# Optimization experiments

Hardware: AMD Instinct MI355X
Metric: run time of the kernel (lower is better)

## Reference

```python
"""Hybrid decoder layer with parallel head groups (Hymba-style), adaLN-conditioned.

Inputs:  x (BATCH, SEQ, D_MODEL) residual stream, c (BATCH, D_MODEL) per-sequence conditioning,
         plus per-layer parameters stacked on a leading DEPTH axis.
Output:  (BATCH, SEQ, D_MODEL).

Per layer:
  mixer sub-layer : adaLN(RMSNorm(x)) -> one combined input projection whose columns are split into
                    [MoBA q | k | v | RG-LRU x-branch | RG-LRU gate-branch];
                    head group A: width-4 causal depthwise conv -> RG-LRU (associative scan) * gelu(gate)
                    head group B: QK-normed NoPE block-sparse attention with learned top-3 block choice
                    each group RMS-normalised, concatenated, one output projection, adaLN gate, residual.
  channel sub-layer: adaLN(RMSNorm(x)) -> up-projection -> width-3 causal depthwise conv -> SiLU-gated
                    product -> down-projection, adaLN gate, residual.
"""
import jax, jax.numpy as jnp
from jax import lax

D_MODEL = 1024
BATCH = 4
SEQ = 8192
DEPTH = 1

ATTN_HEADS = 8
HEAD_DIM = 64
ATTN_WIDTH = ATTN_HEADS * HEAD_DIM
MOBA_BLOCK = 256
MOBA_TOPK = 3
Q_CHUNK = 32
LRU_WIDTH = D_MODEL - ATTN_WIDTH
LRU_HEADS = 8
LRU_HEAD_DIM = LRU_WIDTH // LRU_HEADS
LRU_CONV = 4
LRU_C = 8.0
N_IN = 3 * ATTN_WIDTH + 2 * LRU_WIDTH
D_FF = 2816
FFN_CONV = 3
N_MOD = 6
EPS = 1e-6


def rmsnorm(x, g):
    xf = x.astype(jnp.float32)
    y = xf * lax.rsqrt(jnp.mean(xf * xf, axis=-1, keepdims=True) + EPS)
    return (y * g.astype(jnp.float32)).astype(x.dtype)


def causal_dwconv(x, w, b):
    K = w.shape[0]
    S = x.shape[1]
    xp = jnp.pad(x, ((0, 0), (K - 1, 0), (0, 0)))
    y = xp[:, 0:S] * w[0]
    for j in range(1, K):
        y = y + xp[:, j:j + S] * w[j]
    return y + b


def rg_lru(xb, w_a, b_a, w_x, b_x, lam):
    B, S, _ = xb.shape
    xh = xb.reshape(B, S, LRU_HEADS, LRU_HEAD_DIM)
    r = jax.nn.sigmoid(jnp.einsum('bshi,hij->bshj', xh, w_a).reshape(B, S, LRU_WIDTH) + b_a)
    i = jax.nn.sigmoid(jnp.einsum('bshi,hij->bshj', xh, w_x).reshape(B, S, LRU_WIDTH) + b_x)
    log_a = -LRU_C * r.astype(jnp.float32) * jax.nn.softplus(-lam.astype(jnp.float32))
    a = jnp.exp(log_a)
    u = jnp.sqrt(-jnp.expm1(2.0 * log_a)) * (i * xb).astype(jnp.float32)

    def combine(left, right):
        a1, b1 = left
        a2, b2 = right
        return a1 * a2, a2 * b1 + b2

    _, h = lax.associative_scan(combine, (a, u), axis=1)
    return h.astype(xb.dtype)


def moba_attention(q, k, v):
    B, S, H, Dh = q.shape
    nb = -(-S // MOBA_BLOCK)
    s_pad = nb * MOBA_BLOCK
    pad = ((0, 0), (0, s_pad - S), (0, 0), (0, 0))
    q, k, v = [jnp.pad(t, pad).transpose(0, 2, 1, 3) for t in (q, k, v)]
    k_blk = k.reshape(B, H, nb, MOBA_BLOCK, Dh)
    v_blk = v.reshape(B, H, nb, MOBA_BLOCK, Dh)
    k_mean = jnp.mean(k_blk.astype(jnp.float32), axis=3)
    gate = jnp.einsum('bhsd,bhnd->bhsn', q.astype(jnp.float32), k_mean)
    q_blk_id = jnp.arange(s_pad) // MOBA_BLOCK
    past = jnp.arange(nb)[None, :] < q_blk_id[:, None]
    gate = jnp.where(past, gate, -jnp.inf)
    n_sel = min(MOBA_TOPK, nb)
    top_v, top_i = lax.top_k(gate, n_sel)
    sel_valid = jnp.isfinite(top_v)
    own = jnp.broadcast_to(q_blk_id[None, None, :, None], (B, H, s_pad, 1)).astype(top_i.dtype)
    blk_idx = jnp.concatenate([top_i, own], axis=-1)
    blk_valid = jnp.concatenate([sel_valid, jnp.ones(own.shape, dtype=bool)], axis=-1)

    nc = s_pad // Q_CHUNK

    def to_chunks(t):
        return jnp.moveaxis(t.reshape(B, H, nc, Q_CHUNK, *t.shape[3:]), 2, 0)

    bi = jnp.arange(B)[:, None, None, None]
    hi = jnp.arange(H)[None, :, None, None]
    offs = jnp.arange(MOBA_BLOCK)
    scale = Dh ** -0.5

    def chunk_attn(args):
        c_idx, qc, idx, valid = args
        kg = k_blk[bi, hi, idx]
        vg = v_blk[bi, hi, idx]
        s = jnp.einsum('bhqd,bhqnkd->bhqnk', qc, kg).astype(jnp.float32) * scale
        q_pos = c_idx * Q_CHUNK + jnp.arange(Q_CHUNK)
        k_pos = idx[..., None] * MOBA_BLOCK + offs
        mask = valid[..., None] & (k_pos <= q_pos[:, None, None])
        s = jnp.where(mask, s, -jnp.inf)
        p = jax.nn.softmax(s.reshape(B, H, Q_CHUNK, -1), axis=-1).reshape(s.shape)
        return jnp.einsum('bhqnk,bhqnkd->bhqd', p.astype(vg.dtype), vg)

    out = lax.map(chunk_attn, (jnp.arange(nc), to_chunks(q), to_chunks(blk_idx), to_chunks(blk_valid)))
    out = jnp.moveaxis(out, 0, 2).reshape(B, H, s_pad, Dh)[:, :, :S]
    return out.transpose(0, 2, 1, 3).reshape(B, S, H * Dh)


def setup_inputs(seed: int = 0) -> dict:
    key = jax.random.key(seed)
    ks = jax.random.split(key, 24)
    f32 = jnp.float32
    nrm = lambda k, shape, s: jax.random.normal(k, shape, f32) * s
    gain = lambda k, shape: 1.0 + 0.02 * jax.random.normal(k, shape, f32)
    u = jax.random.uniform(ks[14], (DEPTH, LRU_WIDTH), f32, 0.9, 0.999)
    a_base = u ** (1.0 / LRU_C)
    lru_lambda = jnp.log(a_base) - jnp.log1p(-a_base)
    return {
        "x": jax.random.normal(ks[0], (BATCH, SEQ, D_MODEL), f32),
        "c": jax.random.normal(ks[1], (BATCH, D_MODEL), f32),
        "w_ada": nrm(ks[2], (DEPTH, D_MODEL, N_MOD * D_MODEL), 0.5 * D_MODEL ** -0.5),
        "b_ada": nrm(ks[3], (DEPTH, N_MOD * D_MODEL), 0.02),
        "norm1_g": gain(ks[4], (DEPTH, D_MODEL)),
        "w_in": nrm(ks[5], (DEPTH, D_MODEL, N_IN), D_MODEL ** -0.5),
        "q_norm_g": gain(ks[6], (DEPTH, HEAD_DIM)),
        "k_norm_g": gain(ks[7], (DEPTH, HEAD_DIM)),
        "lru_conv_w": nrm(ks[8], (DEPTH, LRU_CONV, LRU_WIDTH), LRU_CONV ** -0.5),
        "lru_conv_b": nrm(ks[9], (DEPTH, LRU_WIDTH), 0.02),
        "lru_wa": nrm(ks[10], (DEPTH, LRU_HEADS, LRU_HEAD_DIM, LRU_HEAD_DIM), LRU_HEAD_DIM ** -0.5),
        "lru_ba": nrm(ks[11], (DEPTH, LRU_WIDTH), 0.02),
        "lru_wx": nrm(ks[12], (DEPTH, LRU_HEADS, LRU_HEAD_DIM, LRU_HEAD_DIM), LRU_HEAD_DIM ** -0.5),
        "lru_bx": nrm(ks[13], (DEPTH, LRU_WIDTH), 0.02),
        "lru_lambda": lru_lambda,
        "lru_out_g": gain(ks[15], (DEPTH, LRU_WIDTH)),
        "attn_out_g": gain(ks[16], (DEPTH, ATTN_WIDTH)),
        "w_out": nrm(ks[17], (DEPTH, D_MODEL, D_MODEL), D_MODEL ** -0.5),
        "norm2_g": gain(ks[18], (DEPTH, D_MODEL)),
        "w_up": nrm(ks[19], (DEPTH, D_MODEL, 2 * D_FF), D_MODEL ** -0.5),
        "ffn_conv_w": nrm(ks[20], (DEPTH, FFN_CONV, 2 * D_FF), FFN_CONV ** -0.5),
        "ffn_conv_b": nrm(ks[21], (DEPTH, 2 * D_FF), 0.02),
        "w_down": nrm(ks[22], (DEPTH, D_FF, D_MODEL), D_FF ** -0.5),
    }


def reference(x, c, w_ada, b_ada, norm1_g, w_in, q_norm_g, k_norm_g, lru_conv_w, lru_conv_b,
              lru_wa, lru_ba, lru_wx, lru_bx, lru_lambda, lru_out_g, attn_out_g, w_out,
              norm2_g, w_up, ffn_conv_w, ffn_conv_b, w_down):
    B, S, D = x.shape
    for l in range(DEPTH):
        mod = (c @ w_ada[l] + b_ada[l])[:, None, :]
        sh1, sc1, g1, sh2, sc2, g2 = jnp.split(mod, N_MOD, axis=-1)

        h = rmsnorm(x, norm1_g[l]) * (1.0 + sc1) + sh1
        z = h @ w_in[l]
        q, k, v, xr, gr = jnp.split(
            z, [ATTN_WIDTH, 2 * ATTN_WIDTH, 3 * ATTN_WIDTH, 3 * ATTN_WIDTH + LRU_WIDTH], axis=-1)
        q = rmsnorm(q.reshape(B, S, ATTN_HEADS, HEAD_DIM), q_norm_g[l])
        k = rmsnorm(k.reshape(B, S, ATTN_HEADS, HEAD_DIM), k_norm_g[l])
        v = v.reshape(B, S, ATTN_HEADS, HEAD_DIM)
        attn = moba_attention(q, k, v)
        xr = causal_dwconv(xr, lru_conv_w[l], lru_conv_b[l])
        lru = rg_lru(xr, lru_wa[l], lru_ba[l], lru_wx[l], lru_bx[l], lru_lambda[l]) * jax.nn.gelu(gr)
        mix = jnp.concatenate([rmsnorm(lru, lru_out_g[l]), rmsnorm(attn, attn_out_g[l])], axis=-1)
        x = x + g1 * (mix @ w_out[l])

        h2 = rmsnorm(x, norm2_g[l]) * (1.0 + sc2) + sh2
        up = causal_dwconv(h2 @ w_up[l], ffn_conv_w[l], ffn_conv_b[l])
        gate, val = jnp.split(up, 2, axis=-1)
        x = x + g2 * ((jax.nn.silu(gate) * val) @ w_down[l])
    return x
```

## Files before the change

kernel.hip:

```cpp
#include <hip/hip_runtime.h>
#include <cstdio>
#include <cstdint>

#define GAS __attribute__((address_space(1)))
#define LAS __attribute__((address_space(3)))
typedef unsigned short u16;
typedef short s16x8 __attribute__((ext_vector_type(8)));
typedef _Float16 f16x8 __attribute__((ext_vector_type(8)));
typedef __bf16 bf16x8_t __attribute__((ext_vector_type(8)));
typedef float f32x2 __attribute__((ext_vector_type(2)));
typedef float f32x4 __attribute__((ext_vector_type(4)));
typedef float f32x16 __attribute__((ext_vector_type(16)));
typedef unsigned u32x4 __attribute__((ext_vector_type(4)));
typedef unsigned u32x2 __attribute__((ext_vector_type(2)));
typedef GAS unsigned gu32;
#define RLX_AGENT __ATOMIC_RELAXED, __HIP_MEMORY_SCOPE_AGENT

constexpr int D_MODEL = 1024, BATCH = 4, SEQ = 8192, M_TOK = BATCH * SEQ;
constexpr int N_IN = 2560, D_FF = 2816, N_UP = 2 * D_FF, N_MOD = 6 * D_MODEL;
constexpr int NHEAD = 8, HD = 64, AW = 512, NBLK = 32, BLK = 256;
constexpr float EPS = 1e-6f;
constexpr float LOG2E = 1.4426950408889634f;

__device__ __forceinline__ unsigned cvt_pk_bf16(float lo, float hi) { unsigned r; asm volatile("v_cvt_pk_bf16_f32 %0, %1, %2" : "=v"(r) : "v"(lo), "v"(hi)); return r; }
// ... 245 lines not shown
#pragma unroll
                    for (int n = 0; n < 2; ++n)
#pragma unroll
                        for (int i = 0; i < 4; ++i) { float v = cs[bj][n][i]; v += __shfl_xor(v, 1); v += __shfl_xor(v, 2); v += __shfl_xor(v, 4); v += __shfl_xor(v, 8);
                            if (fr == 0) atomicAdd(KM + (((size_t)(b * NBLK + blk) * NHEAD + head) * HD + 32 * bj + 8 * fq + 4 * n + i), v); }
            }
        } else if (type == 2) {
            const int hip = (fr >> 2) & 1, ep = 4 * (fr >> 3) + (fr & 3);
#pragma unroll
            for (int ai = 0; ai < 2; ++ai)
#pragma unroll
                for (int m = 0; m < 4; ++m) { const int kw = ai * HALF + wr * 64 + m * 16 + fr;
#pragma unroll
                    for (int bj = 0; bj < 2; ++bj)
#pragma unroll
                        for (int n = 0; n < 2; ++n) { const f32x4 x = acc[ai][bj][m][n]; const unsigned w0 = cvt_pk_bf16(x[0], x[1]), w1 = cvt_pk_bf16(x[2], x[3]);
                            u16* dst = VT + ((size_t)bh * NBLK + blk) * (BLK * HD) + (((((kw >> 5) * 2 + ((kw >> 4) & 1)) * 2 + bj) * 2 + hip) * 32 + 8 * fq + 4 * n) * 8 + ep;
                            dst[0] = (u16)(w0 & 0xffffu); dst[8] = (u16)(w0 >> 16); dst[16] = (u16)(w1 & 0xffffu); dst[24] = (u16)(w1 >> 16); } }
        } else {
            u16* O = type == 3 ? XR : GG;
#pragma unroll
            for (int ai = 0; ai < 2; ++ai)
#pragma unroll
                for (int m = 0; m < 4; ++m) { const int tok = tok0 + ai * HALF + m * 16; u16* rowp = O + (size_t)tok * AW + head * HD + 8 * fq;
#pragma unroll
                    for (int bj = 0; bj < 2; ++bj) { f32x4 v0 = acc[ai][bj][m][0], v1 = acc[ai][bj][m][1];
                        if (type == 4) {
#pragma unroll
                            for (int i = 0; i < 4; ++i) { v0[i] = gelu_tanh(v0[i]); v1[i] = gelu_tanh(v1[i]); } }
                        u32x4 w; w.x = cvt_pk_bf16(v0[0], v0[1]); w.y = cvt_pk_bf16(v0[2], v0[3]); w.z = cvt_pk_bf16(v1[0], v1[1]); w.w = cvt_pk_bf16(v1[2], v1[3]);
                        *(u32x4*)(rowp + 32 * bj) = w; } }
        }
    }
};

__device__ __forceinline__ float dpp_f(float old, float x, int ctrl) {
    return 0.f; }
#define DPPF(old, x, ctrl) __builtin_bit_cast(float, __builtin_amdgcn_update_dpp(__builtin_bit_cast(int, (float)(old)), __builtin_bit_cast(int, (float)(x)), (ctrl), 0xf, 0xf, false))
struct EpiFFN {
    static constexpr bool PERM = true, MIDK = false;
    u16* ACT; float* RAW; const float* cw; const float* CB2; LAS float* XB; const float* SSQX; const float* BIAS2;
    __device__ __forceinline__ void operator()(const f32x4 (&acc)[2][2][4][2], const Unit& u, int wr, int wc, int fr_, int fq_) const {
        int fr = fr_, fq = fq_; asm volatile("" : "+v"(fr), "+v"(fq));
        const int f0 = u.pn * 128 + wc * 32 + 8 * fq;
        const int b = (u.pm * BM) / SEQ;
        LAS float* R2S = XB + 2048;
        { const int t = (wr * 4 + wc) * 64 + fq * 16 + fr;
          if (t < 256) { const size_t row = (size_t)u.pm * BM + t;
              const f32x4 s0 = *(const f32x4*)(SSQX + row * 16), s1 = *(const f32x4*)(SSQX + row * 16 + 4), s2 = *(const f32x4*)(SSQX + row * 16 + 8), s3 = *(const f32x4*)(SSQX + row * 16 + 12);
              const float ss = (((s0[0] + s0[1]) + (s0[2] + s0[3])) + ((s1[0] + s1[1]) + (s1[2] + s1[3]))) + (((s2[0] + s2[1]) + (s2[2] + s2[3])) + ((s3[0] + s3[1]) + (s3[2] + s3[3])));
              R2S[t] = 1.0f / sqrtf(ss * (1.0f / D_MODEL) + EPS); } }
        asm volatile("s_waitcnt lgkmcnt(0)" ::: "memory"); __builtin_amdgcn_s_barrier(); asm volatile("" ::: "memory");
#define R2(ai, m) (R2S[(ai) * HALF + wr * 64 + (m) * 16 + fr])
#define BBP(kc, bj, n) (*(const f32x4*)(BIAS2 + ((size_t)(kc) * BATCH + b) * N_UP + (bj) * D_FF + f0 + 4 * (n)))
// ... 254 lines not shown
    __device__ __forceinline__ const float* k_norm_g() const { return pa->in[7]; }
    __device__ __forceinline__ const float* lru_conv_w() const { return pa->in[8]; }
    __device__ __forceinline__ const float* lru_conv_b() const { return pa->in[9]; }
    __device__ __forceinline__ const float* lru_wa() const { return pa->in[10]; }
    __device__ __forceinline__ const float* lru_ba() const { return pa->in[11]; }
    __device__ __forceinline__ const float* lru_wx() const { return pa->in[12]; }
    __device__ __forceinline__ const float* lru_bx() const { return pa->in[13]; }
    __device__ __forceinline__ const float* lru_lambda() const { return pa->in[14]; }
    __device__ __forceinline__ const float* lru_out_g() const { return pa->in[15]; }
    __device__ __forceinline__ const float* attn_out_g() const { return pa->in[16]; }
    __device__ __forceinline__ const float* w_out() const { return pa->in[17]; }
    __device__ __forceinline__ const float* norm2_g() const { return pa->in[18]; }
    __device__ __forceinline__ const float* w_up() const { return pa->in[19]; }
    __device__ __forceinline__ const float* ffn_conv_w() const { return pa->in[20]; }
    __device__ __forceinline__ const float* ffn_conv_b() const { return pa->in[21]; }
    __device__ __forceinline__ const float* w_down() const { return pa->in[22]; }
    float* out; unsigned char* ws;
};
#define LDS_WAIT() asm volatile("s_waitcnt lgkmcnt(0)" ::: "memory")

template <int MODE>
__device__ __forceinline__ void p0_transpose_item(const float* W, int K, int N, u16* WT, LAS float* scr, int item, int lane, const float* kscale = nullptr) {
    const int nblk = N / 32, kb = item / nblk, nb = item % nblk, k0 = 64 * kb, n0 = 32 * nb;
#pragma unroll 8
    for (int i = 0; i < 32; ++i) { const int kk = 2 * i + (lane >> 5); float w = W[(size_t)(k0 + kk) * N + n0 + (lane & 31)]; if (MODE == 3) w *= kscale[k0 + kk]; scr[kk * 33 + (lane & 31)] = w; }
    LDS_WAIT(); asm volatile("" ::: "memory");
    const int c = lane & 7;
#pragma unroll
    for (int j = 0; j < 4; ++j) { const int n = (lane >> 3) + 8 * j; const LAS float* s = scr + (8 * c) * 33 + n;
        u32x4 o;
        if (MODE == 1) { o.x = cvt_pk_f16(s[0 * 33], s[1 * 33]); o.y = cvt_pk_f16(s[2 * 33], s[3 * 33]); o.z = cvt_pk_f16(s[4 * 33], s[5 * 33]); o.w = cvt_pk_f16(s[6 * 33], s[7 * 33]); }
        else { o.x = cvt_pk_bf16(s[0 * 33], s[1 * 33]); o.y = cvt_pk_bf16(s[2 * 33], s[3 * 33]); o.z = cvt_pk_bf16(s[4 * 33], s[5 * 33]); o.w = cvt_pk_bf16(s[6 * 33], s[7 * 33]); }
        int nn = n0 + n;
        if (MODE == 1) nn = (nn & ~255) + 128 * ((nn >> 5) & 1) + 32 * ((nn >> 6) & 3) + (nn & 31);
        if (MODE == 2) { const int bj = nn >= D_FF ? 1 : 0, f = nn - bj * D_FF; nn = 256 * (f >> 7) + 128 * bj + (f & 127); }
        *(GAS u32x4*)(WT + (size_t)nn * K + k0 + 8 * c) = o; }
    LDS_WAIT(); asm volatile("" ::: "memory");
}
__device__ __forceinline__ void p0_prologue(Frame& F) {
    unsigned char* wsp = F.ws; asm volatile("" : "+s"(wsp));
    LAS float* cl = (LAS float*)(F.lds + CLDS_OFF);
    for (int i = F.tid; i < BATCH * D_MODEL; i += NT) cl[i] = F.c()[i];
    __syncthreads();
    LAS float* scr = (LAS float*)(F.lds + F.wave * 16384);
    const int gw = F.wave * F.G + F.vcu, NGW = F.G * NWAVES;
    constexpr int I_MOD = N_MOD / 64;
    constexpr int I_IN = (D_MODEL / 64) * (N_IN / 32), I_O = (D_MODEL / 64) * (D_MODEL / 32), I_DN = (D_FF / 64) * (D_MODEL / 32), I_L = 8 * 2;
    constexpr int NITEMS = I_MOD + I_IN + I_O + I_DN + 2 * I_L;
    u16* WinT = (u16*)(wsp + WS_WIN); u16* WoT = (u16*)(wsp + WS_WO); u16* WdT = (u16*)(wsp + WS_WDN);
    u16* WaT = (u16*)(wsp + WS_WA); u16* WxT = (u16*)(wsp + WS_WX);
    float* MOD = (float*)(wsp + WS_MOD);
    for (int it = gw; it < NITEMS; it += NGW) {
        int r = it;
        if (r < I_MOD) {
            const int col = r * 64 + F.lane; float a0 = 0.f, a1 = 0.f, a2 = 0.f, a3 = 0.f;
            const float* wp = F.w_ada() + col;
#pragma unroll 8
            for (int k = 0; k < D_MODEL; ++k) { const float w = wp[(size_t)k * N_MOD];
                a0 += cl[k] * w; a1 += cl[D_MODEL + k] * w; a2 += cl[2 * D_MODEL + k] * w; a3 += cl[3 * D_MODEL + k] * w; }
            const float bb = F.b_ada()[col];
            MOD[col] = a0 + bb; MOD[N_MOD + col] = a1 + bb; MOD[2 * N_MOD + col] = a2 + bb; MOD[3 * N_MOD + col] = a3 + bb;
            continue; }
        r -= I_MOD;
        if (r < I_IN) { p0_transpose_item<1>(F.w_in(), D_MODEL, N_IN, WinT, scr, r, F.lane); continue; } r -= I_IN;
        if (r < I_O) { const int kb = r / (D_MODEL / 32); p0_transpose_item<3>(F.w_out(), D_MODEL, D_MODEL, WoT, scr, r, F.lane, (kb < 8 ? F.lru_out_g() : F.attn_out_g() - AW)); continue; } r -= I_O;

        if (r < I_DN) { p0_transpose_item<0>(F.w_down(), D_FF, D_MODEL, WdT, scr, r, F.lane); continue; } r -= I_DN;
        if (r < I_L) { const int h = r >> 1; p0_transpose_item<0>(F.lru_wa() + h * 4096, 64, 64, WaT + h * 4096, scr, r & 1, F.lane); continue; } r -= I_L;
        { const int h = r >> 1; p0_transpose_item<0>(F.lru_wx() + h * 4096, 64, 64, WxT + h * 4096, scr, r & 1, F.lane); }
    }
}


constexpr int SCL_OFF = RING_BYTES;
__device__ __forceinline__ void p1_upweights(Frame& F, unsigned char* wsp) {
    const float* MODp = (const float*)(wsp + WS_MOD);
    LAS float* SC = (LAS float*)(F.lds + SCL_OFF);
#define SHB(b) ((LAS float*)(F.lds + 16384 * (b) + 8448))
    for (int i = F.tid; i < BATCH * D_MODEL; i += NT) { const int b = i >> 10, k = i & 1023; SC[i] = F.norm2_g()[k] * (1.0f + MODp[(size_t)b * N_MOD + 4096 + k]); SHB(b)[k] = MODp[(size_t)b * N_MOD + 3072 + k]; }
    __syncthreads();
    LAS float* scr = (LAS float*)(F.lds + F.wave * 16384);
    u16* W4 = (u16*)(wsp + WS_WUP4); float* BIAS2 = (float*)(wsp + WS_BIAS2);
    const float* W = F.w_up();
    const int gw = F.wave * F.G + F.vcu, NGW = F.G * NWAVES, lane = F.lane;
    for (int it = gw; it < 4 * (N_UP / 32); it += NGW) {
        const int n0 = 32 * (it >> 2), kc = it & 3;
        float bs0 = 0.f, bs1 = 0.f, bs2 = 0.f, bs3 = 0.f;
#pragma unroll 1
        for (int kb = 4 * kc; kb < 4 * kc + 4; ++kb) {
            const int k0 = 64 * kb;
#pragma unroll 8
            for (int i = 0; i < 32; ++i) { const int kk = 2 * i + (lane >> 5); scr[kk * 33 + (lane & 31)] = W[(size_t)(k0 + kk) * N_UP + n0 + (lane & 31)]; }
            LDS_WAIT(); asm volatile("" ::: "memory");
            { const int n = lane & 31, kh = lane >> 5;
#pragma unroll 8
              for (int kk = 0; kk < 32; ++kk) { const float w = scr[(32 * kh + kk) * 33 + n]; const int k = k0 + 32 * kh + kk;
                  bs0 += SHB(0)[k] * w; bs1 += SHB(1)[k] * w; bs2 += SHB(2)[k] * w; bs3 += SHB(3)[k] * w; } }
            const int c = lane & 7;
#pragma unroll
            for (int j = 0; j < 4; ++j) { const int n = (lane >> 3) + 8 * j; const LAS float* s = scr + (8 * c) * 33 + n;
                int nn = n0 + n; { const int bj = nn >= D_FF ? 1 : 0, f = nn - bj * D_FF; nn = 256 * (f >> 7) + 128 * bj + (f & 127); }
                float wv[8];
#pragma unroll
                for (int e = 0; e < 8; ++e) wv[e] = s[e * 33];
#pragma unroll
                for (int b = 0; b < BATCH; ++b) { const LAS float* sc = SC + b * 1024 + k0 + 8 * c;
                    u32x4 o; o.x = cvt_pk_bf16(wv[0] * sc[0], wv[1] * sc[1]); o.y = cvt_pk_bf16(wv[2] * sc[2], wv[3] * sc[3]); o.z = cvt_pk_bf16(wv[4] * sc[4], wv[5] * sc[5]); o.w = cvt_pk_bf16(wv[6] * sc[6], wv[7] * sc[7]);
                    *(GAS u32x4*)(W4 + ((size_t)b * N_UP + nn) * D_MODEL + k0 + 8 * c) = o; } }
            LDS_WAIT(); asm volatile("" ::: "memory");
        }
        bs0 += __shfl_xor(bs0, 32); bs1 += __shfl_xor(bs1, 32); bs2 += __shfl_xor(bs2, 32); bs3 += __shfl_xor(bs3, 32);
        if (lane < 32) { float* bp = BIAS2 + (size_t)kc * BATCH * N_UP + n0 + lane; bp[0] = bs0; bp[N_UP] = bs1; bp[2 * N_UP] = bs2; bp[3 * N_UP] = bs3; }
    }
}

// ... 59 lines not shown
        for (int s2 = 0; s2 < 2; ++s2) {
            u32x4 pw; pw.x = cvt_pk_bf16(p[8 * s2 + 0], p[8 * s2 + 1]); pw.y = cvt_pk_bf16(p[8 * s2 + 2], p[8 * s2 + 3]); pw.z = cvt_pk_bf16(p[8 * s2 + 4], p[8 * s2 + 5]); pw.w = cvt_pk_bf16(p[8 * s2 + 6], p[8 * s2 + 7]);
            const bf16x8_t pa = __builtin_bit_cast(bf16x8_t, pw);
            o0 = __builtin_amdgcn_mfma_f32_32x32x16_bf16(pa, __builtin_bit_cast(bf16x8_t, vc[2 * s2]), o0, 0, 0, 0);
            o1 = __builtin_amdgcn_mfma_f32_32x32x16_bf16(pa, __builtin_bit_cast(bf16x8_t, vc[2 * s2 + 1]), o1, 0, 0, 0);
        }
#pragma unroll
        for (int s = 0; s < 4; ++s) kc[s] = kn[s];
    }
}
__device__ __forceinline__ void attn_item(Frame& F, int bh, int i, float c1, float c2) {
    unsigned char* wsp = F.ws; asm volatile("" : "+s"(wsp));
    const float* QF = (const float*)(wsp + WS_QF); const u16* KB = (const u16*)(wsp + WS_KB); const u16* VT = (const u16*)(wsp + WS_VT);
    const float* KM = (const float*)(wsp + WS_KM); u16* ATT = (u16*)(wsp + WS_MIX); float* SSQA = (float*)(wsp + WS_SSQA);
    LAS u16* QS = (LAS u16*)(F.lds + AL_QS); LAS u16* SLOT = (LAS u16*)(F.lds + AL_SLOT); LAS float* LSL = (LAS float*)(F.lds + AL_LSL);
    LAS float* KMS = (LAS float*)(F.lds + AL_KMS); LAS u16* LIST = (LAS u16*)(F.lds + AL_LIST); LAS int* CNT = (LAS int*)(F.lds + AL_CNT);
    const int tid = F.tid, lane = F.lane, wave = F.wave, hi = lane >> 5, l31 = lane & 31;
    const int b = bh / NHEAD, h = bh % NHEAD;
    for (int u = tid; u < (3 * 32768 + 3072) / 16; u += NT) *(LAS u32x4*)(F.lds + AL_SLOT + u * 16) = (u32x4){0u, 0u, 0u, 0u};
    if (tid < 32) CNT[tid] = 0;
    for (int u = tid; u < NBLK * HD; u += NT) { const int n = u >> 6, d = u & 63; KMS[u] = KM[(((size_t)(b * NBLK + n)) * NHEAD + h) * HD + d] * (1.0f / 256.0f); }
    __syncthreads();
    {
        const int q = tid >> 1, half = tid & 1;
        const GAS f32x4* qrow = (const GAS f32x4*)(QF + ((size_t)bh * SEQ + (size_t)i * BLK + q) * HD);
        f32x4 qv[16];
#pragma unroll
        for (int d = 0; d < 16; ++d) qv[d] = qrow[d];
#pragma unroll
        for (int d = 0; d < 4; ++d) { const f32x4 a = qv[2 * d], c = qv[2 * d + 1], a2 = qv[8 + 2 * d], c2 = qv[8 + 2 * d + 1];
            u32x4 w, w2; w.x = cvt_pk_bf16(a.x, a.y); w.y = cvt_pk_bf16(a.z, a.w); w.z = cvt_pk_bf16(c.x, c.y); w.w = cvt_pk_bf16(c.z, c.w);
            w2.x = cvt_pk_bf16(a2.x, a2.y); w2.y = cvt_pk_bf16(a2.z, a2.w); w2.z = cvt_pk_bf16(c2.x, c2.y); w2.w = cvt_pk_bf16(c2.z, c2.w);
            if (half) w = w2;
            *(LAS u32x4*)(QS + q * 64 + 32 * half + 8 * d) = w; }
        float v0 = -INFINITY, v1 = -INFINITY, v2 = -INFINITY; int i0 = -1, i1 = -1, i2 = -1;
        for (int nn = 0; nn < 16; ++nn) {
            const int n = 16 * half + nn;
            const LAS f32x4* kr = (const LAS f32x4*)(KMS + n * 64);
            float g = 0.f;
#pragma unroll
            for (int d = 0; d < 16; ++d) { const f32x4 kv = kr[d]; g = fmaf(qv[d].x, kv.x, g); g = fmaf(qv[d].y, kv.y, g); g = fmaf(qv[d].z, kv.z, g); g = fmaf(qv[d].w, kv.w, g); }
            if (n >= i) g = -INFINITY;
            if (g > v0) { v2 = v1; i2 = i1; v1 = v0; i1 = i0; v0 = g; i0 = n; }
            else if (g > v1) { v2 = v1; i2 = i1; v1 = g; i1 = n; }
            else if (g > v2) { v2 = g; i2 = n; }
        }
        const float pv0 = __shfl_xor(v0, 1), pv1 = __shfl_xor(v1, 1), pv2 = __shfl_xor(v2, 1);
        const int pi0 = __shfl_xor(i0, 1), pi1 = __shfl_xor(i1, 1), pi2 = __shfl_xor(i2, 1);
        if (half == 0) {
            float av[3] = {v0, v1, v2}, bv[3] = {pv0, pv1, pv2}; int ai[3] = {i0, i1, i2}, bi[3] = {pi0, pi1, pi2};
            int sel[3]; int pa = 0, pb = 0;
#pragma unroll
            for (int k = 0; k < 3; ++k) {
                const float ca = pa == 0 ? av[0] : (pa == 1 ? av[1] : av[2]); const int cai = pa == 0 ? ai[0] : (pa == 1 ? ai[1] : ai[2]);
                const float cb = pb == 0 ? bv[0] : (pb == 1 ? bv[1] : bv[2]); const int cbi = pb == 0 ? bi[0] : (pb == 1 ? bi[1] : bi[2]);
                if (ca >= cb) { sel[k] = cai; ++pa; } else { sel[k] = cbi; ++pb; }
            }
#pragma unroll
            for (int k = 0; k < 3; ++k) if (sel[k] >= 0) { const int pos = __hip_atomic_fetch_add(&CNT[sel[k]], 1, __ATOMIC_RELAXED, __HIP_MEMORY_SCOPE_WORKGROUP); LIST[sel[k] * 256 + pos] = (u16)(q | (k << 8)); }
        }
    }
    __syncthreads();
    {
        int base = 0;
        for (int j = 0; j < i; ++j) {
            const int cntj = __builtin_amdgcn_readfirstlane(CNT[j]);
            const int ntj = (cntj + 31) >> 5;
            for (int t = base + ((wave - base) & 7); t < base + ntj; t += 8) {
                const int tt = t - base;
                const int ridx = 32 * tt + l31; const bool valid = ridx < cntj;
                const int ent = valid ? (int)LIST[j * 256 + ridx] : 0;
                const int qidx = ent & 255;
                s16x8 qf[4];
#pragma unroll
                for (int s = 0; s < 4; ++s) qf[s] = *(const LAS s16x8*)(QS + qidx * 64 + 16 * s + 8 * hi);
                const size_t boff = ((size_t)bh * NBLK + j) * (BLK * HD) + lane * 8;
                f32x16 o0, o1; float lsum;
                attn_tile(KB + boff, VT + boff, qf, 8, false, 0, qidx, hi, c1, c2, o0, o1, lsum);
                const int srow = valid ? ((ent >> 8) * 256 + qidx) : -1;
// ... 48 lines not shown
        for (int o = 1; o < 64; o <<= 1) { a = fmaxf(a, __shfl_xor(a, o)); c = fmaxf(c, __shfl_xor(c, o)); }
        if (F.tid == 0) { mm[0] = a; mm[1] = c; } }
    __syncthreads();
    const float C = 8.0f * mm[0] * mm[1];
    const float c1 = 0.125f * LOG2E, c2 = C * LOG2E;
    __syncthreads();
    if (F.G == 256) {
        const int xcd = F.vcu >> 5, k = F.vcu & 31;
#pragma unroll 1
        for (int r = 0; r < 4; ++r) attn_item(F, xcd * 4 + r, (r & 1) ? 31 - k : k, c1, c2);
    } else {
        for (int it = F.vcu; it < BATCH * NHEAD * NBLK; it += F.G) attn_item(F, it >> 5, it & 31, c1, c2);
    }
}

constexpr int LL_CW = 0;
template <bool FINAL>
__device__ __forceinline__ void lru_item(Frame& F, int b, int chunk) {
    unsigned char* wsp = F.ws; asm volatile("" : "+s"(wsp));
    const u16* XR = (const u16*)(wsp + WS_XR); const u16* GG = (const u16*)(wsp + WS_GG);
    const u16* WaT = (const u16*)(wsp + WS_WA); const u16* WxT = (const u16*)(wsp + WS_WX);
    float* AGG = (float*)(wsp + WS_AGG); u16* LRU = (u16*)(wsp + WS_MIX); float* SSQL = (float*)(wsp + WS_SSQL);
    const int lane = F.lane, hd = F.wave, hi = lane >> 5, j = lane & 31;
    LAS float* CW = (LAS float*)(F.lds + LL_CW + hd * 1280);
    for (int u = lane; u < 320; u += 64) CW[u] = (u < 256) ? F.lru_conv_w()[(u >> 6) * AW + hd * HD + (u & 63)] : F.lru_conv_b()[hd * HD + (u - 256)];
    LDS_WAIT(); asm volatile("" ::: "memory");
    float ba[2], bx[2], sp8[2], carry[2], arun[2];
#pragma unroll
    for (int ct = 0; ct < 2; ++ct) { const int c = hd * HD + 32 * ct + j; ba[ct] = F.lru_ba()[c]; bx[ct] = F.lru_bx()[c];
        sp8[ct] = 8.0f * log1pf(expf(-F.lru_lambda()[c])); carry[ct] = 0.f; arun[ct] = 1.f;
        if (FINAL) { float hcar = 0.f; for (int cc = 0; cc < chunk; ++cc) { const f32x2 ah = *(const f32x2*)(AGG + (((size_t)(b * 64 + cc)) * AW + c) * 2); hcar = ah.x * hcar + ah.y; } carry[ct] = hcar; } }
    for (int tile = 0; tile < 4; ++tile) {
        const int t0 = chunk * 128 + tile * 32;
        const int pos = t0 + j;
        s16x8 af[4], gf[4];
#pragma unroll
        for (int s = 0; s < 4; ++s) {
            const int ch0 = 16 * s + 8 * hi;
            float xc[8];
            { const LAS f32x4* bp = (const LAS f32x4*)(CW + 256 + ch0); const f32x4 b0 = bp[0], b1 = bp[1];
              xc[0] = b0.x; xc[1] = b0.y; xc[2] = b0.z; xc[3] = b0.w; xc[4] = b1.x; xc[5] = b1.y; xc[6] = b1.z; xc[7] = b1.w; }
            float accv[8];
#pragma unroll
            for (int e = 0; e < 8; ++e) accv[e] = 0.f;
#pragma unroll
            for (int jj = 0; jj < 4; ++jj) {
                const int p = pos - 3 + jj;
                u32x4 xw = (u32x4){0u, 0u, 0u, 0u};
                if (p >= 0) xw = *(const GAS u32x4*)(XR + ((size_t)b * SEQ + p) * AW + hd * HD + ch0);
                const LAS f32x4* wp = (const LAS f32x4*)(CW + jj * 64 + ch0); const f32x4 w0 = wp[0], w1 = wp[1];
                accv[0] += w0.x * bf_lo(xw.x); accv[1] += w0.y * bf_hi(xw.x); accv[2] += w0.z * bf_lo(xw.y); accv[3] += w0.w * bf_hi(xw.y);
                accv[4] += w1.x * bf_lo(xw.z); accv[5] += w1.y * bf_hi(xw.z); accv[6] += w1.z * bf_lo(xw.w); accv[7] += w1.w * bf_hi(xw.w);
            }
#pragma unroll
            for (int e = 0; e < 8; ++e) xc[e] += accv[e];
            u32x4 aw; aw.x = cvt_pk_bf16(xc[0], xc[1]); aw.y = cvt_pk_bf16(xc[2], xc[3]); aw.z = cvt_pk_bf16(xc[4], xc[5]); aw.w = cvt_pk_bf16(xc[6], xc[7]);
            af[s] = __builtin_bit_cast(s16x8, aw);
            if (FINAL) gf[s] = *(const GAS s16x8*)(GG + ((size_t)b * SEQ + pos) * AW + hd * HD + ch0);
        }
        float ssacc[16];
#pragma unroll
        for (int r = 0; r < 16; ++r) ssacc[r] = 0.f;
#pragma unroll
        for (int ct = 0; ct < 2; ++ct) {
            f32x16 aA, aX, aI, aG;
#pragma unroll
            for (int r = 0; r < 16; ++r) { aA[r] = 0.f; aX[r] = 0.f; aI[r] = 0.f; aG[r] = 0.f; }
#pragma unroll
            for (int s = 0; s < 4; ++s) {
                const size_t woff = ((size_t)hd * 64 + 32 * ct + j) * 64 + 16 * s + 8 * hi;
                const s16x8 wa = *(const GAS s16x8*)(WaT + woff), wx = *(const GAS s16x8*)(WxT + woff);
                s16x8 id;
#pragma unroll
                for (int e = 0; e < 8; ++e) id[e] = (16 * s + 8 * hi + e == 32 * ct + j) ? (short)0x3F80 : (short)0;
                const bf16x8_t a = __builtin_bit_cast(bf16x8_t, af[s]);
                aA = __builtin_amdgcn_mfma_f32_32x32x16_bf16(a, __builtin_bit_cast(bf16x8_t, wa), aA, 0, 0, 0);
                aX = __builtin_amdgcn_mfma_f32_32x32x16_bf16(a, __builtin_bit_cast(bf16x8_t, wx), aX, 0, 0, 0);
                aI = __builtin_amdgcn_mfma_f32_32x32x16_bf16(a, __builtin_bit_cast(bf16x8_t, id), aI, 0, 0, 0);
                if (FINAL) aG = __builtin_amdgcn_mfma_f32_32x32x16_bf16(__builtin_bit_cast(bf16x8_t, gf[s]), __builtin_bit_cast(bf16x8_t, id), aG, 0, 0, 0);
            }
            float av[16], uv[16];
#pragma unroll
            for (int r = 0; r < 16; ++r) {
                const float rr = sigmoidf_(aA[r] + ba[ct]), ii = sigmoidf_(aX[r] + bx[ct]);
                const float la = -rr * sp8[ct];
                const float a = __builtin_amdgcn_exp2f(la * LOG2E);
                const float x2 = 2.0f * la;
                const float om = (x2 > -0.05f) ? -x2 * (1.0f + x2 * 0.5f * (1.0f + x2 * (1.0f / 3.0f) * (1.0f + x2 * 0.25f))) : 1.0f - a * a;
                av[r] = a; uv[r] = sqrtf(om) * (ii * aI[r]);
            }
            float Ag[4], Ug[4];
#pragma unroll
            for (int g = 0; g < 4; ++g) { float A = av[4 * g], U = uv[4 * g];
#pragma unroll
                for (int e = 1; e < 4; ++e) { A *= av[4 * g + e]; U = av[4 * g + e] * U + uv[4 * g + e]; }
                Ag[g] = A; Ug[g] = U; }
            float h = carry[ct], ap = arun[ct];
            float hin[4];
#pragma unroll
            for (int g = 0; g < 4; ++g) {
                const float pA = __shfl_xor(Ag[g], 32), pU = __shfl_xor(Ug[g], 32);
                const float fA = hi ? pA : Ag[g], fU = hi ? pU : Ug[g], sA = hi ? Ag[g] : pA, sU = hi ? Ug[g] : pU;
                const float h1 = fA * h + fU;
                hin[g] = hi ? h1 : h;
                h = sA * h1 + sU; ap *= fA * sA;
            }
            carry[ct] = h; arun[ct] = ap;
            if (FINAL) {
#pragma unroll
                for (int g = 0; g < 4; ++g) { float hh = hin[g];
#pragma unroll
                    for (int e = 0; e < 4; ++e) { const int r = 4 * g + e; hh = av[r] * hh + uv[r]; const float o = hh * aG[r]; ssacc[r] += o * o;
                        const size_t tok = (size_t)b * SEQ + t0 + crow(r, hi);
                        LRU[tok * D_MODEL + hd * HD + 32 * ct + j] = (u16)(cvt_pk_bf16(o, 0.f) & 0xffffu); } }
            }
        }
        if (FINAL) {
#pragma unroll
            for (int r = 0; r < 16; ++r) {
                const size_t tok = (size_t)b * SEQ + t0 + crow(r, hi);
                float ss = ssacc[r];
                ss += __shfl_xor(ss, 1); ss += __shfl_xor(ss, 2); ss += __shfl_xor(ss, 4); ss += __shfl_xor(ss, 8); ss += __shfl_xor(ss, 16);
                if (j == 0) SSQL[tok * NHEAD + hd] = ss;
            }
        }
    }
    if (!FINAL) { if (hi == 0) {
#pragma unroll
        for (int ct = 0; ct < 2; ++ct) { const int c = hd * HD + 32 * ct + j; *(f32x2*)(AGG + (((size_t)(b * 64 + chunk)) * AW + c) * 2) = (f32x2){arun[ct], carry[ct]}; } } }
}
template <bool FINAL>
__device__ __forceinline__ void lru_phase(Frame& F) {
    for (int it = F.vcu; it < BATCH * 64; it += F.G) { lru_item<FINAL>(F, it >> 6, it & 63); }
}

__device__ __forceinline__ void mix_phase(Frame& F) {
    unsigned char* wsp = F.ws; asm volatile("" : "+s"(wsp));
    const u16* LRU = (const u16*)(wsp + WS_LRU); const u16* ATT = (const u16*)(wsp + WS_ATT);
    const float* SSQL = (const float*)(wsp + WS_SSQL); const float* SSQA = (const float*)(wsp + WS_SSQA); u16* MIX = (u16*)(wsp + WS_MIX);
    const int gw = F.vcu * NWAVES + F.wave, NGW = F.G * NWAVES, lane = F.lane;
    const f32x4 gl0 = *(const f32x4*)(F.lru_out_g() + 8 * lane), gl1 = *(const f32x4*)(F.lru_out_g() + 8 * lane + 4);
    const f32x4 ga0 = *(const f32x4*)(F.attn_out_g() + 8 * lane), ga1 = *(const f32x4*)(F.attn_out_g() + 8 * lane + 4);
    for (int m = gw; m < M_TOK; m += NGW) {
        const f32x4 s0 = *(const GAS f32x4*)(SSQL + (size_t)m * 8), s1 = *(const GAS f32x4*)(SSQL + (size_t)m * 8 + 4);
        const f32x4 t0 = *(const GAS f32x4*)(SSQA + (size_t)m * 8), t1 = *(const GAS f32x4*)(SSQA + (size_t)m * 8 + 4);
        const float ssl = ((s0.x + s0.y) + (s0.z + s0.w)) + ((s1.x + s1.y) + (s1.z + s1.w));
        const float ssa = ((t0.x + t0.y) + (t0.z + t0.w)) + ((t1.x + t1.y) + (t1.z + t1.w));
// ... 126 lines not shown
```

Measured before the change: 1.366 ms.

## Retile LRU/gate buffers, vectorize weight transposes, use MFMA for MoBA block scoring

The XR and GG projection outputs move from row-major storage to per-(batch, 32-token, head) tiles that match the LRU MFMA fragment loads, and the LRU per-head weights get a matching fragment-ordered layout. The LRU output is staged through LDS so it is written to global memory as coalesced 16-byte rows instead of scattered 2-byte stores. Weight-transpose prologue loads become float4 vector loads. The MoBA top-3 block-scoring dot products switch from scalar FMAs to split-bf16 (hi/lo) MFMA, with a deterministic index tie-break added to the merge. Together these aim to reduce uncoalesced memory traffic and scalar ALU work, at the cost of more LDS use and a small precision change in block selection.

```diff
diff --git a/kernel.hip b/kernel.hip
--- a/kernel.hip
+++ b/kernel.hip
@@ -291,14 +291,15 @@
 #pragma unroll
             for (int ai = 0; ai < 2; ++ai)
 #pragma unroll
-                for (int m = 0; m < 4; ++m) { const int tok = tok0 + ai * HALF + m * 16; u16* rowp = O + (size_t)tok * AW + head * HD + 8 * fq;
+                for (int m = 0; m < 4; ++m) { const int tok = tok0 + ai * HALF + m * 16, sq = tok % SEQ;
+                    u16* tilep = O + ((((size_t)b * (SEQ / 32) + (sq >> 5)) * NHEAD + head) * 2048) + (sq & 31) * 8;
 #pragma unroll
                     for (int bj = 0; bj < 2; ++bj) { f32x4 v0 = acc[ai][bj][m][0], v1 = acc[ai][bj][m][1];
                         if (type == 4) {
 #pragma unroll
                             for (int i = 0; i < 4; ++i) { v0[i] = gelu_tanh(v0[i]); v1[i] = gelu_tanh(v1[i]); } }
                         u32x4 w; w.x = cvt_pk_bf16(v0[0], v0[1]); w.y = cvt_pk_bf16(v0[2], v0[3]); w.z = cvt_pk_bf16(v1[0], v1[1]); w.w = cvt_pk_bf16(v1[2], v1[3]);
-                        *(u32x4*)(rowp + 32 * bj) = w; } }
+                        *(u32x4*)(tilep + (4 * bj + fq) * 256) = w; } }
         }
     }
 };
@@ -599,8 +600,10 @@
 template <int MODE>
 __device__ __forceinline__ void p0_transpose_item(const float* W, int K, int N, u16* WT, LAS float* scr, int item, int lane, const float* kscale = nullptr) {
     const int nblk = N / 32, kb = item / nblk, nb = item % nblk, k0 = 64 * kb, n0 = 32 * nb;
-#pragma unroll 8
-    for (int i = 0; i < 32; ++i) { const int kk = 2 * i + (lane >> 5); float w = W[(size_t)(k0 + kk) * N + n0 + (lane & 31)]; if (MODE == 3) w *= kscale[k0 + kk]; scr[kk * 33 + (lane & 31)] = w; }
+#pragma unroll
+    for (int i = 0; i < 8; ++i) { const int f = i * 64 + lane, kk = f >> 3, n4 = f & 7;
+        f32x4 w = *(const GAS f32x4*)(W + (size_t)(k0 + kk) * N + n0 + 4 * n4); if (MODE == 3) w *= kscale[k0 + kk];
+        LAS float* d = scr + kk * 33 + 4 * n4; d[0] = w.x; d[1] = w.y; d[2] = w.z; d[3] = w.w; }
     LDS_WAIT(); asm volatile("" ::: "memory");
     const int c = lane & 7;
 #pragma unroll
@@ -611,7 +614,8 @@
         int nn = n0 + n;
         if (MODE == 1) nn = (nn & ~255) + 128 * ((nn >> 5) & 1) + 32 * ((nn >> 6) & 3) + (nn & 31);
         if (MODE == 2) { const int bj = nn >= D_FF ? 1 : 0, f = nn - bj * D_FF; nn = 256 * (f >> 7) + 128 * bj + (f & 127); }
-        *(GAS u32x4*)(WT + (size_t)nn * K + k0 + 8 * c) = o; }
+        if (MODE == 4) *(GAS u32x4*)(WT + (((nn >> 5) * 4 + (c >> 1)) * 512 + ((c & 1) * 32 + (nn & 31)) * 8)) = o;
+        else *(GAS u32x4*)(WT + (size_t)nn * K + k0 + 8 * c) = o; }
     LDS_WAIT(); asm volatile("" ::: "memory");
 }
 __device__ __forceinline__ void p0_prologue(Frame& F) {
@@ -632,7 +636,7 @@
         if (r < I_MOD) {
             const int col = r * 64 + F.lane; float a0 = 0.f, a1 = 0.f, a2 = 0.f, a3 = 0.f;
             const float* wp = F.w_ada() + col;
-#pragma unroll 8
+#pragma unroll 64
             for (int k = 0; k < D_MODEL; ++k) { const float w = wp[(size_t)k * N_MOD];
                 a0 += cl[k] * w; a1 += cl[D_MODEL + k] * w; a2 += cl[2 * D_MODEL + k] * w; a3 += cl[3 * D_MODEL + k] * w; }
             const float bb = F.b_ada()[col];
@@ -643,8 +647,8 @@
         if (r < I_O) { const int kb = r / (D_MODEL / 32); p0_transpose_item<3>(F.w_out(), D_MODEL, D_MODEL, WoT, scr, r, F.lane, (kb < 8 ? F.lru_out_g() : F.attn_out_g() - AW)); continue; } r -= I_O;
 
         if (r < I_DN) { p0_transpose_item<0>(F.w_down(), D_FF, D_MODEL, WdT, scr, r, F.lane); continue; } r -= I_DN;
-        if (r < I_L) { const int h = r >> 1; p0_transpose_item<0>(F.lru_wa() + h * 4096, 64, 64, WaT + h * 4096, scr, r & 1, F.lane); continue; } r -= I_L;
-        { const int h = r >> 1; p0_transpose_item<0>(F.lru_wx() + h * 4096, 64, 64, WxT + h * 4096, scr, r & 1, F.lane); }
+        if (r < I_L) { const int h = r >> 1; p0_transpose_item<4>(F.lru_wa() + h * 4096, 64, 64, WaT + h * 4096, scr, r & 1, F.lane); continue; } r -= I_L;
+        { const int h = r >> 1; p0_transpose_item<4>(F.lru_wx() + h * 4096, 64, 64, WxT + h * 4096, scr, r & 1, F.lane); }
     }
 }
 
@@ -666,8 +670,10 @@
 #pragma unroll 1
         for (int kb = 4 * kc; kb < 4 * kc + 4; ++kb) {
             const int k0 = 64 * kb;
-#pragma unroll 8
-            for (int i = 0; i < 32; ++i) { const int kk = 2 * i + (lane >> 5); scr[kk * 33 + (lane & 31)] = W[(size_t)(k0 + kk) * N_UP + n0 + (lane & 31)]; }
+#pragma unroll
+            for (int i = 0; i < 8; ++i) { const int f = i * 64 + lane, kk = f >> 3, n4 = f & 7;
+                const f32x4 w = *(const GAS f32x4*)(W + (size_t)(k0 + kk) * N_UP + n0 + 4 * n4);
+                LAS float* d = scr + kk * 33 + 4 * n4; d[0] = w.x; d[1] = w.y; d[2] = w.z; d[3] = w.w; }
             LDS_WAIT(); asm volatile("" ::: "memory");
             { const int n = lane & 31, kh = lane >> 5;
 #pragma unroll 8
@@ -773,39 +779,45 @@
     for (int u = tid; u < NBLK * HD; u += NT) { const int n = u >> 6, d = u & 63; KMS[u] = KM[(((size_t)(b * NBLK + n)) * NHEAD + h) * HD + d] * (1.0f / 256.0f); }
     __syncthreads();
     {
-        const int q = tid >> 1, half = tid & 1;
+        const int q = 32 * wave + l31;
         const GAS f32x4* qrow = (const GAS f32x4*)(QF + ((size_t)bh * SEQ + (size_t)i * BLK + q) * HD);
-        f32x4 qv[16];
-#pragma unroll
-        for (int d = 0; d < 16; ++d) qv[d] = qrow[d];
-#pragma unroll
-        for (int d = 0; d < 4; ++d) { const f32x4 a = qv[2 * d], c = qv[2 * d + 1], a2 = qv[8 + 2 * d], c2 = qv[8 + 2 * d + 1];
-            u32x4 w, w2; w.x = cvt_pk_bf16(a.x, a.y); w.y = cvt_pk_bf16(a.z, a.w); w.z = cvt_pk_bf16(c.x, c.y); w.w = cvt_pk_bf16(c.z, c.w);
-            w2.x = cvt_pk_bf16(a2.x, a2.y); w2.y = cvt_pk_bf16(a2.z, a2.w); w2.z = cvt_pk_bf16(c2.x, c2.y); w2.w = cvt_pk_bf16(c2.z, c2.w);
-            if (half) w = w2;
-            *(LAS u32x4*)(QS + q * 64 + 32 * half + 8 * d) = w; }
+        f32x16 p;
+#pragma unroll
+        for (int r = 0; r < 16; ++r) p[r] = 0.f;
+#pragma unroll
+        for (int s = 0; s < 4; ++s) {
+            const f32x4 qa = qrow[4 * s + 2 * hi], qc = qrow[4 * s + 2 * hi + 1];
+            u32x4 qh; qh.x = cvt_pk_bf16(qa.x, qa.y); qh.y = cvt_pk_bf16(qa.z, qa.w); qh.z = cvt_pk_bf16(qc.x, qc.y); qh.w = cvt_pk_bf16(qc.z, qc.w);
+            u32x4 ql; ql.x = cvt_pk_bf16(qa.x - bf_lo(qh.x), qa.y - bf_hi(qh.x)); ql.y = cvt_pk_bf16(qa.z - bf_lo(qh.y), qa.w - bf_hi(qh.y));
+            ql.z = cvt_pk_bf16(qc.x - bf_lo(qh.z), qc.y - bf_hi(qh.z)); ql.w = cvt_pk_bf16(qc.z - bf_lo(qh.w), qc.w - bf_hi(qh.w));
+            *(LAS u32x4*)(QS + q * 64 + 16 * s + 8 * hi) = qh;
+            const LAS f32x4* kr = (const LAS f32x4*)(KMS + l31 * 64 + 16 * s + 8 * hi);
+            const f32x4 ka = kr[0], kc = kr[1];
+            u32x4 kh; kh.x = cvt_pk_bf16(ka.x, ka.y); kh.y = cvt_pk_bf16(ka.z, ka.w); kh.z = cvt_pk_bf16(kc.x, kc.y); kh.w = cvt_pk_bf16(kc.z, kc.w);
+            u32x4 kl; kl.x = cvt_pk_bf16(ka.x - bf_lo(kh.x), ka.y - bf_hi(kh.x)); kl.y = cvt_pk_bf16(ka.z - bf_lo(kh.y), ka.w - bf_hi(kh.y));
+            kl.z = cvt_pk_bf16(kc.x - bf_lo(kh.z), kc.y - bf_hi(kh.z)); kl.w = cvt_pk_bf16(kc.z - bf_lo(kh.w), kc.w - bf_hi(kh.w));
+            p = __builtin_amdgcn_mfma_f32_32x32x16_bf16(__builtin_bit_cast(bf16x8_t, kl), __builtin_bit_cast(bf16x8_t, qh), p, 0, 0, 0);
+            p = __builtin_amdgcn_mfma_f32_32x32x16_bf16(__builtin_bit_cast(bf16x8_t, kh), __builtin_bit_cast(bf16x8_t, ql), p, 0, 0, 0);
+            p = __builtin_amdgcn_mfma_f32_32x32x16_bf16(__builtin_bit_cast(bf16x8_t, kh), __builtin_bit_cast(bf16x8_t, qh), p, 0, 0, 0);
+        }
         float v0 = -INFINITY, v1 = -INFINITY, v2 = -INFINITY; int i0 = -1, i1 = -1, i2 = -1;
-        for (int nn = 0; nn < 16; ++nn) {
-            const int n = 16 * half + nn;
-            const LAS f32x4* kr = (const LAS f32x4*)(KMS + n * 64);
-            float g = 0.f;
-#pragma unroll
-            for (int d = 0; d < 16; ++d) { const f32x4 kv = kr[d]; g = fmaf(qv[d].x, kv.x, g); g = fmaf(qv[d].y, kv.y, g); g = fmaf(qv[d].z, kv.z, g); g = fmaf(qv[d].w, kv.w, g); }
-            if (n >= i) g = -INFINITY;
+#pragma unroll
+        for (int r = 0; r < 16; ++r) {
+            const int n = crow(r, hi); const float g = (n < i) ? p[r] : -INFINITY;
             if (g > v0) { v2 = v1; i2 = i1; v1 = v0; i1 = i0; v0 = g; i0 = n; }
             else if (g > v1) { v2 = v1; i2 = i1; v1 = g; i1 = n; }
             else if (g > v2) { v2 = g; i2 = n; }
         }
-        const float pv0 = __shfl_xor(v0, 1), pv1 = __shfl_xor(v1, 1), pv2 = __shfl_xor(v2, 1);
-        const int pi0 = __shfl_xor(i0, 1), pi1 = __shfl_xor(i1, 1), pi2 = __shfl_xor(i2, 1);
-        if (half == 0) {
+        const float pv0 = __shfl_xor(v0, 32), pv1 = __shfl_xor(v1, 32), pv2 = __shfl_xor(v2, 32);
+        const int pi0 = __shfl_xor(i0, 32), pi1 = __shfl_xor(i1, 32), pi2 = __shfl_xor(i2, 32);
+        if (hi == 0) {
             float av[3] = {v0, v1, v2}, bv[3] = {pv0, pv1, pv2}; int ai[3] = {i0, i1, i2}, bi[3] = {pi0, pi1, pi2};
             int sel[3]; int pa = 0, pb = 0;
 #pragma unroll
             for (int k = 0; k < 3; ++k) {
                 const float ca = pa == 0 ? av[0] : (pa == 1 ? av[1] : av[2]); const int cai = pa == 0 ? ai[0] : (pa == 1 ? ai[1] : ai[2]);
                 const float cb = pb == 0 ? bv[0] : (pb == 1 ? bv[1] : bv[2]); const int cbi = pb == 0 ? bi[0] : (pb == 1 ? bi[1] : bi[2]);
-                if (ca >= cb) { sel[k] = cai; ++pa; } else { sel[k] = cbi; ++pb; }
+                if (ca > cb || (ca == cb && (cbi < 0 || (cai >= 0 && cai < cbi)))) { sel[k] = cai; ++pa; } else { sel[k] = cbi; ++pb; }
             }
 #pragma unroll
             for (int k = 0; k < 3; ++k) if (sel[k] >= 0) { const int pos = __hip_atomic_fetch_add(&CNT[sel[k]], 1, __ATOMIC_RELAXED, __HIP_MEMORY_SCOPE_WORKGROUP); LIST[sel[k] * 256 + pos] = (u16)(q | (k << 8)); }
@@ -900,18 +912,20 @@
     const u16* WaT = (const u16*)(wsp + WS_WA); const u16* WxT = (const u16*)(wsp + WS_WX);
     float* AGG = (float*)(wsp + WS_AGG); u16* LRU = (u16*)(wsp + WS_MIX); float* SSQL = (float*)(wsp + WS_SSQL);
     const int lane = F.lane, hd = F.wave, hi = lane >> 5, j = lane & 31;
-    LAS float* CW = (LAS float*)(F.lds + LL_CW + hd * 1280);
+    LAS float* CW = (LAS float*)(F.lds + LL_CW + hd * 2048);
+    LAS u16* OT = (LAS u16*)(F.lds + 16384 + hd * 4096);
     for (int u = lane; u < 320; u += 64) CW[u] = (u < 256) ? F.lru_conv_w()[(u >> 6) * AW + hd * HD + (u & 63)] : F.lru_conv_b()[hd * HD + (u - 256)];
+    CW[320 + lane] = F.lru_ba()[hd * HD + lane]; CW[384 + lane] = F.lru_bx()[hd * HD + lane]; CW[448 + lane] = 8.0f * log1pf(expf(-F.lru_lambda()[hd * HD + lane]));
     LDS_WAIT(); asm volatile("" ::: "memory");
-    float ba[2], bx[2], sp8[2], carry[2], arun[2];
-#pragma unroll
-    for (int ct = 0; ct < 2; ++ct) { const int c = hd * HD + 32 * ct + j; ba[ct] = F.lru_ba()[c]; bx[ct] = F.lru_bx()[c];
-        sp8[ct] = 8.0f * log1pf(expf(-F.lru_lambda()[c])); carry[ct] = 0.f; arun[ct] = 1.f;
+    float carry[2], arun[2];
+#pragma unroll
+    for (int ct = 0; ct < 2; ++ct) { const int c = hd * HD + 32 * ct + j; carry[ct] = 0.f; arun[ct] = 1.f;
         if (FINAL) { float hcar = 0.f; for (int cc = 0; cc < chunk; ++cc) { const f32x2 ah = *(const f32x2*)(AGG + (((size_t)(b * 64 + cc)) * AW + c) * 2); hcar = ah.x * hcar + ah.y; } carry[ct] = hcar; } }
     for (int tile = 0; tile < 4; ++tile) {
         const int t0 = chunk * 128 + tile * 32;
+        const u16* WaTt = WaT; const u16* WxTt = WxT; int jt = j; asm volatile("" : "+s"(WaTt), "+s"(WxTt), "+v"(jt));
         const int pos = t0 + j;
-        s16x8 af[4], gf[4];
+        s16x8 af[4];
 #pragma unroll
         for (int s = 0; s < 4; ++s) {
             const int ch0 = 16 * s + 8 * hi;
@@ -925,7 +939,7 @@
             for (int jj = 0; jj < 4; ++jj) {
                 const int p = pos - 3 + jj;
                 u32x4 xw = (u32x4){0u, 0u, 0u, 0u};
-                if (p >= 0) xw = *(const GAS u32x4*)(XR + ((size_t)b * SEQ + p) * AW + hd * HD + ch0);
+                if (p >= 0) xw = *(const GAS u32x4*)(XR + ((((size_t)b * (SEQ / 32) + (p >> 5)) * NHEAD + hd) * 2048) + ((s * 2 + hi) * 32 + (p & 31)) * 8);
                 const LAS f32x4* wp = (const LAS f32x4*)(CW + jj * 64 + ch0); const f32x4 w0 = wp[0], w1 = wp[1];
                 accv[0] += w0.x * bf_lo(xw.x); accv[1] += w0.y * bf_hi(xw.x); accv[2] += w0.z * bf_lo(xw.y); accv[3] += w0.w * bf_hi(xw.y);
                 accv[4] += w1.x * bf_lo(xw.z); accv[5] += w1.y * bf_hi(xw.z); accv[6] += w1.z * bf_lo(xw.w); accv[7] += w1.w * bf_hi(xw.w);
@@ -934,38 +948,53 @@
             for (int e = 0; e < 8; ++e) xc[e] += accv[e];
             u32x4 aw; aw.x = cvt_pk_bf16(xc[0], xc[1]); aw.y = cvt_pk_bf16(xc[2], xc[3]); aw.z = cvt_pk_bf16(xc[4], xc[5]); aw.w = cvt_pk_bf16(xc[6], xc[7]);
             af[s] = __builtin_bit_cast(s16x8, aw);
-            if (FINAL) gf[s] = *(const GAS s16x8*)(GG + ((size_t)b * SEQ + pos) * AW + hd * HD + ch0);
+            __builtin_amdgcn_sched_barrier(0);
         }
         float ssacc[16];
 #pragma unroll
         for (int r = 0; r < 16; ++r) ssacc[r] = 0.f;
 #pragma unroll
         for (int ct = 0; ct < 2; ++ct) {
-            f32x16 aA, aX, aI, aG;
-#pragma unroll
-            for (int r = 0; r < 16; ++r) { aA[r] = 0.f; aX[r] = 0.f; aI[r] = 0.f; aG[r] = 0.f; }
-#pragma unroll
-            for (int s = 0; s < 4; ++s) {
-                const size_t woff = ((size_t)hd * 64 + 32 * ct + j) * 64 + 16 * s + 8 * hi;
-                const s16x8 wa = *(const GAS s16x8*)(WaT + woff), wx = *(const GAS s16x8*)(WxT + woff);
-                s16x8 id;
-#pragma unroll
-                for (int e = 0; e < 8; ++e) id[e] = (16 * s + 8 * hi + e == 32 * ct + j) ? (short)0x3F80 : (short)0;
-                const bf16x8_t a = __builtin_bit_cast(bf16x8_t, af[s]);
-                aA = __builtin_amdgcn_mfma_f32_32x32x16_bf16(a, __builtin_bit_cast(bf16x8_t, wa), aA, 0, 0, 0);
-                aX = __builtin_amdgcn_mfma_f32_32x32x16_bf16(a, __builtin_bit_cast(bf16x8_t, wx), aX, 0, 0, 0);
-                aI = __builtin_amdgcn_mfma_f32_32x32x16_bf16(a, __builtin_bit_cast(bf16x8_t, id), aI, 0, 0, 0);
-                if (FINAL) aG = __builtin_amdgcn_mfma_f32_32x32x16_bf16(__builtin_bit_cast(bf16x8_t, gf[s]), __builtin_bit_cast(bf16x8_t, id), aG, 0, 0, 0);
+            float av[16], uv[16];
+            {
+                f32x16 aA, aX;
+#pragma unroll
+                for (int r = 0; r < 16; ++r) { aA[r] = 0.f; aX[r] = 0.f; }
+#pragma unroll
+                for (int s = 0; s < 4; ++s) {
+                    const size_t woff = (size_t)hd * 4096 + (ct * 4 + s) * 512 + lane * 8;
+                    const s16x8 wa = *(const GAS s16x8*)(WaTt + woff), wx = *(const GAS s16x8*)(WxTt + woff);
+                    const bf16x8_t a = __builtin_bit_cast(bf16x8_t, af[s]);
+                    aA = __builtin_amdgcn_mfma_f32_32x32x16_bf16(a, __builtin_bit_cast(bf16x8_t, wa), aA, 0, 0, 0);
+                    aX = __builtin_amdgcn_mfma_f32_32x32x16_bf16(a, __builtin_bit_cast(bf16x8_t, wx), aX, 0, 0, 0);
+                }
+                const float bac = CW[320 + 32 * ct + jt], bxc = CW[384 + 32 * ct + jt], sp8c = CW[448 + 32 * ct + jt];
+#pragma unroll
+                for (int r = 0; r < 16; ++r) {
+                    const float rr = sigmoidf_(aA[r] + bac), ii = sigmoidf_(aX[r] + bxc);
+                    const float la = -rr * sp8c;
+                    const float a = __builtin_amdgcn_exp2f(la * LOG2E);
+                    const float x2 = 2.0f * la;
+                    const float om = (x2 > -0.05f) ? -x2 * (1.0f + x2 * 0.5f * (1.0f + x2 * (1.0f / 3.0f) * (1.0f + x2 * 0.25f))) : 1.0f - a * a;
+                    av[r] = a; uv[r] = __builtin_amdgcn_sqrtf(om) * ii;
+                }
             }
-            float av[16], uv[16];
-#pragma unroll
-            for (int r = 0; r < 16; ++r) {
-                const float rr = sigmoidf_(aA[r] + ba[ct]), ii = sigmoidf_(aX[r] + bx[ct]);
-                const float la = -rr * sp8[ct];
-                const float a = __builtin_amdgcn_exp2f(la * LOG2E);
-                const float x2 = 2.0f * la;
-                const float om = (x2 > -0.05f) ? -x2 * (1.0f + x2 * 0.5f * (1.0f + x2 * (1.0f / 3.0f) * (1.0f + x2 * 0.25f))) : 1.0f - a * a;
-                av[r] = a; uv[r] = sqrtf(om) * (ii * aI[r]);
+            f32x16 aG;
+            {
+                f32x16 aI;
+#pragma unroll
+                for (int r = 0; r < 16; ++r) { aI[r] = 0.f; aG[r] = 0.f; }
+#pragma unroll
+                for (int s = 0; s < 4; ++s) {
+                    s16x8 id;
+#pragma unroll
+                    for (int e = 0; e < 8; ++e) id[e] = (16 * s + 8 * hi + e == 32 * ct + jt) ? (short)0x3F80 : (short)0;
+                    aI = __builtin_amdgcn_mfma_f32_32x32x16_bf16(__builtin_bit_cast(bf16x8_t, af[s]), __builtin_bit_cast(bf16x8_t, id), aI, 0, 0, 0);
+                    if (FINAL) { const s16x8 gfr = *(const GAS s16x8*)(GG + ((((size_t)b * (SEQ / 32) + (t0 >> 5)) * NHEAD + hd) * 2048) + s * 512 + lane * 8);
+                        aG = __builtin_amdgcn_mfma_f32_32x32x16_bf16(__builtin_bit_cast(bf16x8_t, gfr), __builtin_bit_cast(bf16x8_t, id), aG, 0, 0, 0); }
+                }
+#pragma unroll
+                for (int r = 0; r < 16; ++r) uv[r] *= aI[r];
             }
             float Ag[4], Ug[4];
 #pragma unroll
@@ -989,8 +1018,7 @@
                 for (int g = 0; g < 4; ++g) { float hh = hin[g];
 #pragma unroll
                     for (int e = 0; e < 4; ++e) { const int r = 4 * g + e; hh = av[r] * hh + uv[r]; const float o = hh * aG[r]; ssacc[r] += o * o;
-                        const size_t tok = (size_t)b * SEQ + t0 + crow(r, hi);
-                        LRU[tok * D_MODEL + hd * HD + 32 * ct + j] = (u16)(cvt_pk_bf16(o, 0.f) & 0xffffu); } }
+                        OT[crow(r, hi) * 64 + 32 * ct + j] = (u16)(cvt_pk_bf16(o, 0.f) & 0xffffu); } }
             }
         }
         if (FINAL) {
@@ -1001,6 +1029,12 @@
                 ss += __shfl_xor(ss, 1); ss += __shfl_xor(ss, 2); ss += __shfl_xor(ss, 4); ss += __shfl_xor(ss, 8); ss += __shfl_xor(ss, 16);
                 if (j == 0) SSQL[tok * NHEAD + hd] = ss;
             }
+            LDS_WAIT(); asm volatile("" ::: "memory");
+#pragma unroll
+            for (int it = 0; it < 4; ++it) { const int c = lane + 64 * it, row = c >> 3, ch = c & 7;
+                const u32x4 w = *(const LAS u32x4*)(OT + row * 64 + 8 * ch);
+                *(GAS u32x4*)(LRU + ((size_t)b * SEQ + t0 + row) * D_MODEL + hd * HD + 8 * ch) = w; }
+            LDS_WAIT(); asm volatile("" ::: "memory");
         }
     }
     if (!FINAL) { if (hi == 0) {
```

Measured after the change: 1.317 ms. 1.04x faster.
